# Kernel tuning notes

Hardware: AMD Instinct MI355X
Metric: run time of the kernel (lower is better)

The kernel has to match this reference:

```python
import math
import jax, jax.numpy as jnp
from jax import lax

D_MODEL = 1024
BATCH = 8
SEQ = 2048
DEPTH = 2

CTX_LEN = 256
GRID_W = 64
D_FF = 2816
N_MOD = 9
EPS = 1e-6

RWKV_HEADS = 4
RWKV_HEAD_DIM = 64
D_RWKV = RWKV_HEADS * RWKV_HEAD_DIM
DECAY_LORA = 64
AAA_LORA = 64
GATE_LORA = 128
GN_EPS = 64e-5
NORM_EPS = 1e-12
D_CONV = 256
CONV_WIDTH = 31
DIFF_HEADS = 4
DIFF_QK_DIM = 64
DIFF_V_DIM = 2 * DIFF_QK_DIM
D_DIFF = DIFF_HEADS * DIFF_V_DIM
Q_BLOCK = 128
ROPE_THETA = 10000.0
AXIS_DIM = DIFF_QK_DIM // 2
ROPE_FREQS = AXIS_DIM // 2

D_MIX = D_RWKV + D_CONV + D_DIFF
RWKV_IN = 3 * D_RWKV + 2 * DECAY_LORA + 2 * AAA_LORA + GATE_LORA
CONV_IN = 2 * D_CONV
DIFF_IN = 2 * DIFF_HEADS * 2 * DIFF_QK_DIM + D_DIFF
P_IN = RWKV_IN + CONV_IN + DIFF_IN


f32 = jnp.float32


def rmsnorm(x, g, eps=EPS):
    xf = x.astype(f32)
    y = xf * lax.rsqrt(jnp.mean(xf * xf, axis=-1, keepdims=True) + eps)
    return (y * g.astype(f32)).astype(x.dtype)


def layernorm(x, g, b, eps):
    xf = x.astype(f32)
    mu = jnp.mean(xf, axis=-1, keepdims=True)
    xc = xf - mu
    var = jnp.mean(xc * xc, axis=-1, keepdims=True)
    return (xc * lax.rsqrt(var + eps) * g.astype(f32) + b.astype(f32)).astype(x.dtype)


def modulate(h, shift, scale):
    return h * (1.0 + scale) + shift


def swiglu(h, w_in, w_out):
    gate, up = jnp.split(h @ w_in, 2, axis=-1)
    return (jax.nn.silu(gate) * up) @ w_out


def to_heads(t):
    return t.reshape(t.shape[:-1] + (RWKV_HEADS, RWKV_HEAD_DIM))


def centred_shift(f, mu_prev, mu_next):
    zero = jnp.zeros_like(f[:, :1])
    prev = jnp.concatenate([zero, f[:, :-1]], axis=1)
    nxt = jnp.concatenate([f[:, 1:], zero], axis=1)
    return f + mu_prev * (prev - f) + mu_next * (nxt - f)


def rwkv_prepare(f, mu, w0, w2, a0, a2, g2, kk_scale, ka_scale):
    b, n, _ = f.shape
    f = centred_shift(f, mu[0], mu[1])
    r = f[..., 0:D_RWKV]
    k = f[..., D_RWKV:2 * D_RWKV]
    v = f[..., 2 * D_RWKV:3 * D_RWKV]
    o = 3 * D_RWKV
    wd = f[..., o:o + 2 * DECAY_LORA].reshape(b, n, 2, DECAY_LORA)
    o = o + 2 * DECAY_LORA
    ad = f[..., o:o + 2 * AAA_LORA].reshape(b, n, 2, AAA_LORA)
    o = o + 2 * AAA_LORA
    gd = f[..., o:o + GATE_LORA]
    w_raw = w0[:, None, None, :] + jnp.einsum('bndr,drc->dbnc', jnp.tanh(wd), w2)
    decay = jnp.exp(-jnp.exp(-jax.nn.softplus(-w_raw.astype(f32)) - 0.5))
    a = jax.nn.sigmoid((a0[:, None, None, :] + jnp.einsum('bndr,drc->dbnc', ad, a2)).astype(f32))
    g = jax.nn.sigmoid(gd) @ g2
    kk = to_heads((k * kk_scale).astype(f32))
    kk = kk * lax.rsqrt(jnp.sum(kk * kk, axis=-1, keepdims=True) + NORM_EPS)
    k_dir = k.astype(f32)[None] * (1.0 + (a - 1.0) * ka_scale.astype(f32))
    return (to_heads(r.astype(f32)), to_heads(v.astype(f32)), g, to_heads(k_dir),
            to_heads(decay), -kk, kk[None] * to_heads(a))


def wkv_scan(r, decay, k, v, avec, bvec, s0, reverse):
    xs = tuple(jnp.moveaxis(t, 1, 0) for t in (r, decay, k, v, avec, bvec))

    def step(s, inp):
        r_t, w_t, k_t, v_t, a_t, b_t = inp
        sa = jnp.einsum('bhij,bhj->bhi', s, a_t)
        s = s * w_t[:, :, None, :] + sa[..., None] * b_t[:, :, None, :] + v_t[..., None] * k_t[:, :, None, :]
        y = jnp.einsum('bhij,bhj->bhi', s, r_t)
        return s, y

    s_final, ys = lax.scan(step, s0, xs, reverse=reverse)
    return jnp.moveaxis(ys, 0, 1), s_final


def rwkv_finish(y, r, k2, v, g, rk, ln_g, ln_b):
    b, n = y.shape[:2]
    yn = layernorm(y, ln_g.reshape(RWKV_HEADS, RWKV_HEAD_DIM), ln_b.reshape(RWKV_HEADS, RWKV_HEAD_DIM), GN_EPS)
    bonus = jnp.sum(r * (k2[0] + k2[1]) * rk.astype(f32), axis=-1, keepdims=True) * v
    return ((yn + bonus).reshape(b, n, D_RWKV) * g.astype(f32)).astype(g.dtype)


def conv_module(f, dw_w, dw_b, ln_g, ln_b):
    val, gate = jnp.split(f, 2, axis=-1)
    h = val * jax.nn.sigmoid(gate)
    h = lax.conv_general_dilated(h, dw_w[:, None, :].astype(h.dtype), window_strides=(1,),
                                 padding=((CONV_WIDTH // 2, CONV_WIDTH // 2),),
                                 dimension_numbers=('NWC', 'WIO', 'NWC'),
                                 feature_group_count=D_CONV) + dw_b
    return jax.nn.silu(layernorm(h, ln_g, ln_b, 1e-5))


def rope_2d_tables(n_rows):
    row = jnp.repeat(jnp.arange(n_rows, dtype=jnp.int32), GRID_W)
    col = jnp.tile(jnp.arange(GRID_W, dtype=jnp.int32), n_rows)
    inv = 1.0 / (ROPE_THETA ** (jnp.arange(ROPE_FREQS, dtype=f32) * 2.0 / AXIS_DIM))
    ang = jnp.stack([row, col], axis=-1).astype(f32)[..., None] * inv
    return jnp.cos(ang), jnp.sin(ang)


def apply_rope_2d(t, cos, sin):
    ts = t.astype(f32).reshape(t.shape[:-1] + (2, 2, ROPE_FREQS))
    t1 = ts[..., 0, :]
    t2 = ts[..., 1, :]
    cs = cos[None, :, None, None]
    sn = sin[None, :, None, None]
    out = jnp.stack([t1 * cs - t2 * sn, t2 * cs + t1 * sn], axis=-2)
    return out.reshape(t.shape).astype(t.dtype)


def diff_qkv(f):
    b, n, _ = f.shape
    hq = DIFF_HEADS * 2 * DIFF_QK_DIM
    q = f[..., 0:hq].reshape(b, n, DIFF_HEADS, 2, DIFF_QK_DIM)
    k = f[..., hq:2 * hq].reshape(b, n, DIFF_HEADS, 2, DIFF_QK_DIM)
    v = f[..., 2 * hq:].reshape(b, n, DIFF_HEADS, DIFF_V_DIM)
    return q, k, v


def diff_attend(q, k, v, lam):
    s = jnp.einsum('bqhmd,bkhmd->bhmqk', q, k).astype(f32) * (DIFF_QK_DIM ** -0.5)
    p = jax.nn.softmax(s, axis=-1)
    attn = p[:, :, 0] - lam * p[:, :, 1]
    return jnp.einsum('bhqk,bkhe->bqhe', attn.astype(v.dtype), v)


def diff_heads_out(o, norm_g, lam_init):
    b, n = o.shape[:2]
    return (rmsnorm(o, norm_g, 1e-5) * (1.0 - lam_init)).reshape(b, n, D_DIFF)


def token_mix(hx, hc, layer, w_in, w_out, mu, w0, w2, a0, a2, g2, kk_s, ka_s, rk, lnx_g, lnx_b,
              dw_w, dw_b, cln_g, cln_b, lam_vecs, dnorm_g, cos, sin, need_ctx):
    b, n, _ = hx.shape
    fx = hx @ w_in
    fc = hc @ w_in
    ax, bx, cx = fx[..., :RWKV_IN], fx[..., RWKV_IN:RWKV_IN + CONV_IN], fx[..., RWKV_IN + CONV_IN:]
    ac, bc, cc = fc[..., :RWKV_IN], fc[..., RWKV_IN:RWKV_IN + CONV_IN], fc[..., RWKV_IN + CONV_IN:]

    r_x, v_x, g_x, k_x2, w_x2, av_x, bv_x2 = rwkv_prepare(ax, mu, w0, w2, a0, a2, g2, kk_s, ka_s)
    r_c, v_c, g_c, k_c2, w_c2, av_c, bv_c2 = rwkv_prepare(ac, mu, w0, w2, a0, a2, g2, kk_s, ka_s)
    s0 = jnp.zeros((b, RWKV_HEADS, RWKV_HEAD_DIM, RWKV_HEAD_DIM), f32)
    y_cf, s_cf = wkv_scan(r_c, w_c2[0], k_c2[0], v_c, av_c, bv_c2[0], s0, False)
    y_cb, s_cb = wkv_scan(r_c, w_c2[1], k_c2[1], v_c, av_c, bv_c2[1], s0, True)
    y_xf, _ = wkv_scan(r_x, w_x2[0], k_x2[0], v_x, av_x, bv_x2[0], s_cf, False)
    y_xb, _ = wkv_scan(r_x, w_x2[1], k_x2[1], v_x, av_x, bv_x2[1], s_cb, True)
    out_a_x = rwkv_finish(y_xf + y_xb, r_x, k_x2, v_x, g_x, rk, lnx_g, lnx_b)

    out_b_x = conv_module(bx, dw_w, dw_b, cln_g, cln_b)

    lam_init = 0.8 - 0.6 * math.exp(-0.3 * layer)
    lv = lam_vecs.astype(f32)
    lam = jnp.exp(jnp.sum(lv[0] * lv[1])) - jnp.exp(jnp.sum(lv[2] * lv[3])) + lam_init
    q_x, k_x, v_xa = diff_qkv(cx)
    q_c, k_c, v_ca = diff_qkv(cc)
    q_x = apply_rope_2d(q_x, cos, sin)
    k_x = apply_rope_2d(k_x, cos, sin)
    k_all = jnp.concatenate([k_x, k_c], axis=1)
    v_all = jnp.concatenate([v_xa, v_ca], axis=1)
    nb = n // Q_BLOCK
    qb = jnp.moveaxis(q_x.reshape(b, nb, Q_BLOCK, DIFF_HEADS, 2, DIFF_QK_DIM), 1, 0)
    ob = lax.map(lambda qq: diff_attend(qq, k_all, v_all, lam), qb)
    o_x = jnp.moveaxis(ob, 0, 1).reshape(b, n, DIFF_HEADS, DIFF_V_DIM)
    out_c_x = diff_heads_out(o_x, dnorm_g, lam_init)

    out_x = jnp.concatenate([out_a_x, out_b_x, out_c_x], axis=-1) @ w_out
    if not need_ctx:
        return out_x, None
    out_a_c = rwkv_finish(y_cf + y_cb, r_c, k_c2, v_c, g_c, rk, lnx_g, lnx_b)
    out_b_c = conv_module(bc, dw_w, dw_b, cln_g, cln_b)
    out_c_c = diff_heads_out(diff_attend(q_c, k_c, v_ca, lam), dnorm_g, lam_init)
    out_c = jnp.concatenate([out_a_c, out_b_c, out_c_c], axis=-1) @ w_out
    return out_x, out_c


def setup_inputs(seed: int = 0) -> dict:
    key = jax.random.key(seed)
    ks = jax.random.split(key, 32)

    def nrm(k, shape, scale):
        return jax.random.normal(k, shape, f32) * scale

    return {
        'x': nrm(ks[0], (BATCH, SEQ, D_MODEL), 1.0),
        'c': nrm(ks[1], (BATCH, D_MODEL), 1.0),
        'ctx': nrm(ks[2], (BATCH, CTX_LEN, D_MODEL), 1.0),
        'c_ctx': nrm(ks[3], (D_MODEL,), 1.0),
        'ada_w': nrm(ks[4], (DEPTH, D_MODEL, N_MOD * D_MODEL), 0.5 * D_MODEL ** -0.5),
        'ada_b': nrm(ks[5], (DEPTH, N_MOD * D_MODEL), 0.02),
        'norm_g': 1.0 + nrm(ks[6], (DEPTH, 3, D_MODEL), 0.02),
        'ffn_w_in': nrm(ks[7], (DEPTH, 2, D_MODEL, 2 * D_FF), D_MODEL ** -0.5),
        'ffn_w_out': nrm(ks[8], (DEPTH, 2, D_FF, D_MODEL), D_FF ** -0.5),
        'mix_w_in': nrm(ks[9], (DEPTH, D_MODEL, P_IN), D_MODEL ** -0.5),
        'mix_w_out': nrm(ks[10], (DEPTH, D_MIX, D_MODEL), D_MIX ** -0.5),
        'rwkv_mu': jax.random.uniform(ks[11], (DEPTH, 2, RWKV_IN), f32, 0.0, 0.5),
# ... rest of the reference not shown
```

## Files before the change

### kernel.hip

```cpp
#include <hip/hip_runtime.h>
#include <hip/hip_bf16.h>
#include <hip/hip_cooperative_groups.h>
#include <cstdio>
namespace cg = cooperative_groups;

typedef unsigned short u16;
using bf16x8 = __attribute__((ext_vector_type(8))) short;
using s16x4 = __attribute__((ext_vector_type(4))) short;
using f32x4 = __attribute__((ext_vector_type(4))) float;
using f32x16 = __attribute__((ext_vector_type(16))) float;
#define DI __device__ __forceinline__

constexpr int D = 1024, TX = 16384, TCX = 2048, T = 18432, DFF = 2816, PINP = 3328;
constexpr int NTHR = 512;
#define MIXPROBE 0
constexpr int LDS_BYTES = 131072 + 256;
constexpr int LDS_CTL = 131072;

constexpr size_t WS_WIN = 0;
constexpr size_t WS_WOUT = WS_WIN + 2ull * 5632 * 1024 * 2;
constexpr size_t WS_MIN = WS_WOUT + 2ull * 1024 * 2816 * 2;
constexpr size_t WS_MOUT = WS_MIN + 3328ull * 1024 * 2;
constexpr size_t WS_XC = WS_MOUT + 1024ull * 1024 * 2;
constexpr size_t WS_MOD = WS_XC + 2048ull * 1024 * 4;
// ... 109 lines not shown
  float* mod = (float*)(p.ws + WS_MOD);
  for (int o = tid; o < 576; o += NTHR) {
    int m = o >> 6, ln = o & 63;
    float s = 0.f;
#pragma unroll
    for (int ww = 0; ww < 8; ++ww) s += red[(ww * 9 + m) * 64 + ln];
    mod[(size_t)(l2 * 9 + m) * 9216 + n0 + ln] = s + p.ada_b[l2 * 9216 + n0 + ln];
  }
  __syncthreads();
}

DI void misc_item(const P& p) {
  const int tid = otid();
  float* rope = (float*)(p.ws + WS_ROPE);
  for (int i = tid; i < 1024; i += NTHR) {
    int pos = i >> 4, f = i & 15;
    float inv = exp2f(-(float)f * (13.287712379549449f / 16.f));
    float ang = (float)pos * inv;
    float kq = rintf(ang * 0.15915494309189535f);
    float r = fmaf(-kq, 6.28125f, ang);
    r = fmaf(-kq, 1.9353071795864769e-3f, r);
    rope[i * 2 + 0] = cosf(r);
    rope[i * 2 + 1] = sinf(r);
  }
  if (tid < 2) {
    const float* lv = p.lam + tid * 256;
    float s1 = 0.f, s2 = 0.f;
    for (int i = 0; i < 64; ++i) { s1 += lv[i] * lv[64 + i]; s2 += lv[128 + i] * lv[192 + i]; }
    float li = 0.8f - 0.6f * expf(-0.3f * (float)tid);
    float* mf = (float*)(p.ws + WS_MISC);
    mf[tid] = expf(s1) - expf(s2) + li;
    mf[2 + tid] = li;
  }
  if (tid >= 8 && tid < 32) ((unsigned*)(p.ws + WS_MISC))[tid] = 0u;
}

DI void lora_item(const P& p, int i) {
  u16* LW = (u16*)(p.ws + WS_LORA);
  const int tid = otid();
#pragma unroll
  for (int q = 0; q < 4; ++q) {
    const int e = i * 2048 + q * NTHR + tid;
    float v;
    if (e < 131072) {
      const int e1 = e & 65535, r = e1 & 63, c = (e1 >> 6) & 255, ld = e1 >> 14;
      const float* src = e < 65536 ? p.w2 : p.a2;
      v = src[((size_t)ld * 64 + r) * 256 + c];
    } else {
      const int e1 = e - 131072, r = e1 & 127, c = (e1 >> 7) & 255, l_ = e1 >> 15;
      v = p.g2[((size_t)l_ * 128 + r) * 256 + c];
    }
    LW[e] = f2bf(v);
  }
}

DI void prep_phase(const P& p, int l) {
  const int nconv = 2816 + 1408 + 832 + 256;
  const int total = nconv + (l == 0 ? 289 + 96 : 0);
  for (int it = obid(); it < total; it += gridDim.x) {
    if (it < 2816) {
      int s = it / 1408, r = it % 1408;
      tr_tile(p.ffn_w_in + (size_t)(l * 2 + s) * 1024 * 5632, 5632, 1024, (u16*)(p.ws + WS_WIN) + (size_t)s * 5632 * 1024, r / 88, r % 88, 1);
    } else if (it < 2816 + 1408) {
      int q = it - 2816; int s = q / 704, r = q % 704;
      tr_tile(p.ffn_w_out + (size_t)(l * 2 + s) * 2816 * 1024, 1024, 2816, (u16*)(p.ws + WS_WOUT) + (size_t)s * 1024 * 2816, r / 16, r % 16, 0);
    } else if (it < 2816 + 1408 + 832) {
      int r = it - 4224;
      tr_tile(p.mix_w_in + (size_t)l * 1024 * 3200, 3200, 1024, (u16*)(p.ws + WS_MIN), r / 52, r % 52, 2);
    } else if (it < nconv) {
      int r = it - 5056;
      tr_tile(p.mix_w_out + (size_t)l * 1024 * 1024, 1024, 1024, (u16*)(p.ws + WS_MOUT), r / 16, r % 16, 0);
    } else if (it < nconv + 288) {
      mod_item(p, it - nconv);
    } else if (it == nconv + 288) {
      misc_item(p);
    } else {
      lora_item(p, it - nconv - 289);
    }
  }
}

DI void norm_phase(const P& p, int l, int gi, int si, bool first, int rows, int nslab = 0) {
  const int lane = otid() & 63, w = otid() >> 6;
  const float* modb = (const float*)(p.ws + WS_MOD);
  u16* H = (u16*)(p.ws + WS_H);
  const float* g = p.norm_g + (size_t)(l * 3 + gi) * 1024;
  const int nw = (int)gridDim.x * 8, wid = obid() * 8 + w;
  const int per = nw >> 3;
  const bool grouped = (nw & 7) == 0 && per > 0 && (2048 % per) == 0;
  const int grp = grouped ? wid / per : 0, sub = grouped ? wid - grp * per : 0;
  const int nx = grouped ? 2048 / per : 0;
  const int nsteps = grouped ? nx + ((rows > TX) ? (TCX + nw - 1) / nw : 0) : (rows + nw - 1) / nw;
  int cur_m = -1;
  f32x4 A[4], B[4];
  for (int st = 0; st < nsteps; ++st) {
    int row;
    if (!grouped) { row = st * nw + wid; if (row >= rows) break; }
    else if (st < nx) row = grp * 2048 + st * per + sub;
    else { row = TX + (st - nx) * nw + wid; if (row >= rows) break; }
    const int mrow = row < TX ? (row >> 11) : 8;
    if (mrow != cur_m) {
      const float* md = modb + (size_t)(l * 9 + mrow) * 9216;
#pragma unroll
      for (int c = 0; c < 4; ++c) {
        const int k = (c >> 1) * 512 + lane * 8 + (c & 1) * 4;
        const f32x4 g4 = *(const f32x4*)&g[k], sh = *(const f32x4*)&md[si * 1024 + k], sc = *(const f32x4*)&md[(si + 1) * 1024 + k];
        A[c] = g4 * (sc + 1.f); B[c] = sh;
      }
      cur_m = mrow;
    }
    const float* src = first ? (row < TX ? p.x + (size_t)row * D : p.ctx + (size_t)(row - TX) * D) : xrow(p, row);
    f32x4 v[4];
    const bool addsl = nslab > 0 && row >= TX;
#pragma unroll
    for (int c = 0; c < 4; ++c) v[c] = *(const f32x4*)&src[(c >> 1) * 512 + lane * 8 + (c & 1) * 4];
    if (addsl) {
      const float* sl = (const float*)(p.ws + WS_SLAB) + (size_t)(row - TX) * D;
      for (int q = 0; q < nslab; ++q) {
#pragma unroll
        for (int c = 0; c < 4; ++c) v[c] += *(const f32x4*)&sl[(size_t)q * TCX * D + (c >> 1) * 512 + lane * 8 + (c & 1) * 4];
      }
    }
    float ss = 0.f;
#pragma unroll
    for (int c = 0; c < 4; ++c) ss += v[c][0] * v[c][0] + v[c][1] * v[c][1] + v[c][2] * v[c][2] + v[c][3] * v[c][3];
    ss = wave_sum(ss);
    const float rstd = rsqrtf(ss * (1.f / 1024.f) + 1e-6f);
    float* xd = xrow(p, row);
#pragma unroll
    for (int c2 = 0; c2 < 2; ++c2) {
      const f32x4 ha = v[2 * c2] * rstd * A[2 * c2] + B[2 * c2], hb = v[2 * c2 + 1] * rstd * A[2 * c2 + 1] + B[2 * c2 + 1];
      *(uint4*)&H[(size_t)row * 1024 + c2 * 512 + lane * 8] = make_uint4(pack2(ha[0], ha[1]), pack2(ha[2], ha[3]), pack2(hb[0], hb[1]), pack2(hb[2], hb[3]));
      if (first || addsl) { *(f32x4*)&xd[c2 * 512 + lane * 8] = v[2 * c2]; *(f32x4*)&xd[c2 * 512 + lane * 8 + 4] = v[2 * c2 + 1]; }
    }
  }
}

DI void final_phase(const P& p) {
  const int lane = otid() & 63, w = otid() >> 6;
  float4 gq[4];
#pragma unroll
  for (int c = 0; c < 4; ++c) gq[c] = ((const float4*)p.final_g)[c * 64 + lane];
  for (int row = obid() * 8 + w; row < TX; row += gridDim.x * 8) {
    float* src = p.out + (size_t)row * D;
    float4 v[4];
    float ss = 0.f;
#pragma unroll
    for (int c = 0; c < 4; ++c) {
      v[c] = ((const float4*)src)[c * 64 + lane];
      ss += v[c].x * v[c].x + v[c].y * v[c].y + v[c].z * v[c].z + v[c].w * v[c].w;
    }
    ss = wave_sum(ss);
    const float rstd = rsqrtf(ss * (1.f / 1024.f) + 1e-6f);
#pragma unroll
    for (int c = 0; c < 4; ++c) {
      const float4 g4 = gq[c];
      float4 o = make_float4(v[c].x * rstd * g4.x, v[c].y * rstd * g4.y, v[c].z * rstd * g4.z, v[c].w * rstd * g4.w);
      ((float4*)src)[c * 64 + lane] = o;
    }
  }
}

#define LAS __attribute__((address_space(3)))
constexpr int BM = 256, BK = 64, HALF = 128, HTB = HALF * BK * 2;
DI int lds_byte(int r, int c) { const int st = (r >> 4) * 2 + (c >> 5), rr = r & 15, cc = c & 31, ob = rr * 64 + cc * 2; return st * 1024 + (ob ^ (((ob >> 9) & 1) << 5)); }
DI void stage_rc(int b, int& R, int& C) { const int st = b / 1024, sb = b % 1024, swz = sb ^ (((sb >> 9) & 1) << 5); R = (st >> 1) * 16 + swz / 64; C = (st & 1) * 32 + (swz % 64) / 2; }
// ... 14 lines not shown
      const int r = (int)L - nwg, tt = r / S, q = r - tt * S, nkp = nkt >> 1;
      const int kp0 = (q * nkp) / S, kp1 = ((q + 1) * nkp) / S;
      u.pm = nM + tt / nN; u.pn = tt % nN; u.k0 = 2 * kp0; u.nkt = 2 * (kp1 - kp0); u.q = q;
      return true;
    }
    int wgid = (int)L; { const int q = nwg / 8, r = nwg % 8, xcd = wgid % 8, off = wgid / 8; wgid = (xcd < r ? xcd * (q + 1) : r * (q + 1) + (xcd - r) * q) + off; }
    const int nig = 8 * nN, gid = wgid / nig, fm = gid * 8, gsz = (nM - fm) < 8 ? (nM - fm) : 8;
    u.pm = fm + ((wgid % nig) % gsz); u.pn = (wgid % nig) / gsz; u.k0 = 0; u.nkt = nkt; u.q = 0; return true;
  }
};

struct EpiSwiglu {
  static constexpr bool PERM = true;
  u16* ACT;
  DI void operator()(const f32x4 (&acc)[2][2][4][2], const Unit& u, int wr, int wc, int fr, int fq) const {
    const int row0 = u.pm * BM + wr * 64 + fr, col0 = u.pn * 128 + wc * 32 + 8 * fq;
#pragma unroll
    for (int ai = 0; ai < 2; ++ai)
#pragma unroll
      for (int m = 0; m < 4; ++m) {
        const int row = row0 + ai * HALF + m * 16;
        float v[8];
#pragma unroll
        for (int n = 0; n < 2; ++n)
#pragma unroll
          for (int e = 0; e < 4; ++e) { const float gt = acc[ai][0][m][n][e], up = acc[ai][1][m][n][e]; v[n * 4 + e] = gt * sigm(gt) * up; }
        uint4 o; o.x = pack2(v[0], v[1]); o.y = pack2(v[2], v[3]); o.z = pack2(v[4], v[5]); o.w = pack2(v[6], v[7]);
        *(uint4*)&ACT[(size_t)row * DFF + col0] = o;
      }
  }
};
struct EpiResid {
  static constexpr bool PERM = false;
  float* out; unsigned char* ws; int l, gidx, half, tail;
  DI void operator()(const f32x4 (&acc)[2][2][4][2], const Unit& u, int wr, int wc, int fr, int fq) const {
    float* xc = (float*)(ws + WS_XC); const float* mod = (const float*)(ws + WS_MOD); float* slab = (float*)(ws + WS_SLAB);
    const float sc = half ? 0.5f : 1.f;
    const int brow = u.pm * BM;
    const int mrow = brow < TX ? (brow >> 11) : 8;
    const int col0 = u.pn * BM + wc * 32 + 4 * fq;
    const float* gate = mod + (size_t)(l * 9 + mrow) * 9216 + gidx * 1024 + col0;
    f32x4 gv[2][2];
#pragma unroll
    for (int bj = 0; bj < 2; ++bj)
#pragma unroll
      for (int n = 0; n < 2; ++n) gv[bj][n] = *(const f32x4*)(gate + bj * HALF + n * 16) * sc;
    if (tail && brow >= TX) {
      float* sp0 = slab + ((size_t)u.q * TCX + (size_t)(brow - TX + wr * 64 + fr)) * D + col0;
#pragma unroll
      for (int ai = 0; ai < 2; ++ai)
#pragma unroll
        for (int m = 0; m < 4; ++m)
#pragma unroll
          for (int bj = 0; bj < 2; ++bj)
#pragma unroll
            for (int n = 0; n < 2; ++n) *(f32x4*)(sp0 + (size_t)(ai * HALF + m * 16) * D + bj * HALF + n * 16) = gv[bj][n] * acc[ai][bj][m][n];
      return;
    }
#pragma unroll
    for (int ai = 0; ai < 2; ++ai) {
      f32x4 xv[4][2][2];
      float* xp0 = (brow < TX ? out + (size_t)(brow + ai * HALF + wr * 64 + fr) * D : xc + (size_t)(brow - TX + ai * HALF + wr * 64 + fr) * D) + col0;
#pragma unroll
      for (int m = 0; m < 4; ++m)
#pragma unroll
        for (int bj = 0; bj < 2; ++bj)
#pragma unroll
          for (int n = 0; n < 2; ++n) xv[m][bj][n] = *(const f32x4*)(xp0 + (size_t)m * 16 * D + bj * HALF + n * 16);
#pragma unroll
      for (int m = 0; m < 4; ++m)
#pragma unroll
        for (int bj = 0; bj < 2; ++bj)
#pragma unroll
          for (int n = 0; n < 2; ++n) *(f32x4*)(xp0 + (size_t)m * 16 * D + bj * HALF + n * 16) = xv[m][bj][n] + gv[bj][n] * acc[ai][bj][m][n];
    }
  }
};
struct EpiMix {
  static constexpr bool PERM = false;
  unsigned char* ws;
  DI void operator()(const f32x4 (&acc)[2][2][4][2], const Unit& u, int wr, int wc, int fr, int fq) const {
    const float* rope = (const float*)(ws + WS_ROPE);
    const int brow = u.pm * BM, bcol = u.pn * BM;
    const bool isx = brow < TX;
    const int bb = isx ? (brow >> 11) : ((brow - TX) >> 8);
#pragma unroll
    for (int bj = 0; bj < 2; ++bj) {
      const int base32 = bcol + bj * HALF + wc * 32;
      if (base32 >= 3200) continue;
      if (base32 < 1664) {
        u16* dst; int ld, cb;
        if (base32 < 1152) { dst = (u16*)(ws + WS_FR); ld = 1152; cb = base32; }
        else { dst = (u16*)(ws + WS_FC); ld = 512; cb = base32 - 1152; }
#pragma unroll
        for (int ai = 0; ai < 2; ++ai)
#pragma unroll
          for (int m = 0; m < 4; ++m) {
            const int row = brow + ai * HALF + wr * 64 + m * 16 + fr;
            const uint2 q0 = make_uint2(pack2(acc[ai][bj][m][0][0], acc[ai][bj][m][0][1]), pack2(acc[ai][bj][m][0][2], acc[ai][bj][m][0][3]));
            const uint2 q1 = make_uint2(pack2(acc[ai][bj][m][1][0], acc[ai][bj][m][1][1]), pack2(acc[ai][bj][m][1][2], acc[ai][bj][m][1][3]));
            const bool od = fq & 1;
// ... 287 lines not shown
      const float kkn = k * kks[j] * rs;
      const float k0 = k * (1.f + (a0 - 1.f) * kas[j]), k1 = k * (1.f + (a1 - 1.f) * kas[j]);
      bsp += r * (k0 + k1) * rkc[j];
      o_r[j] = r; o_v[j] = v; o_a[j] = -kkn; o_w0[j] = sd0; o_w1[j] = sd1; o_k0[j] = k0; o_k1[j] = k1; o_b0[j] = kkn * a0; o_b1[j] = kkn * a1; o_g[j] = cg[j];
    }
#define PK4(a_) make_uint2(pack2(a_[0], a_[1]), pack2(a_[2], a_[3]))
    if ((nt & 1) == 0) {
      lo_[0] = PK4(o_r); lo_[1] = PK4(o_v); lo_[2] = PK4(o_a); lo_[3] = PK4(o_w0); lo_[4] = PK4(o_w1);
      lo_[5] = PK4(o_k0); lo_[6] = PK4(o_k1); lo_[7] = PK4(o_b0); lo_[8] = PK4(o_b1); lo_[9] = PK4(o_g);
    } else {
      const size_t o = (size_t)(t0 + tk) * 256 + h * 64 + (nt >> 1) * 32 + kc * 8;
#define ST8(dst, a_, li) do { const uint2 hi_ = PK4(a_); *(uint4*)&(dst)[o] = make_uint4(lo_[li].x, lo_[li].y, hi_.x, hi_.y); } while (0)
      ST8(SC + 0 * AS, o_r, 0); ST8(SC + 1 * AS, o_v, 1); ST8(SC + 2 * AS, o_a, 2); ST8(SC + 3 * AS, o_w0, 3); ST8(SC + 4 * AS, o_w1, 4);
      ST8(SC + 5 * AS, o_k0, 5); ST8(SC + 6 * AS, o_k1, 6); ST8(SC + 7 * AS, o_b0, 7); ST8(SC + 8 * AS, o_b1, 8); ST8(Gp, o_g, 9);
#undef ST8
    }
  }
  bsp += __shfl_xor(bsp, 16); bsp += __shfl_xor(bsp, 32);
#pragma unroll
  for (int pp = 0; pp < 2; ++pp) {
    const int c8 = h * 64 + pp * 32 + kc * 8;
    const f32x4 va = *(const f32x4*)&fr_[512 + c8], vb = *(const f32x4*)&fr_[512 + c8 + 4];
    float oa[4], ob2[4];
#pragma unroll
    for (int j = 0; j < 4; ++j) { oa[j] = bsp * va[j]; ob2[j] = bsp * vb[j]; }
    const uint2 l2 = PK4(oa), h2 = PK4(ob2);
    *(uint4*)&BON[(size_t)(t0 + tk) * 256 + c8] = make_uint4(l2.x, l2.y, h2.x, h2.y);
  }
#undef PK4
#undef LOADW
  __syncthreads();
}

DI void conv_item(const P& p, int l, int item, const float (&wreg)[31], const float bias) {
  float* hb = (float*)smem;
  float* ob = hb + 62 * 256;
  const int tid = otid();
  const int t0 = item * 32;
  int L, n0;
  if (t0 < TX) { L = 2048; n0 = t0 & 2047; } else { L = 256; n0 = (t0 - TX) & 255; }
  const u16* FC = (const u16*)(p.ws + WS_FC);
  const int c = tid & 255, ph = tid >> 8;
  {
    uint4 vv_[4], gg_[4];
#pragma unroll
    for (int q = 0; q < 4; ++q) {
      const int idx = q * NTHR + tid;
      const int rr = idx >> 5, cq = (idx & 31) * 8;
      const int n = n0 + rr - 15;
      const bool ok = rr < 62 && n >= 0 && n < L;
      const size_t row = ok ? (size_t)(t0 + rr - 15) : (size_t)t0;
      vv_[q] = *(const uint4*)&FC[row * 512 + cq]; gg_[q] = *(const uint4*)&FC[row * 512 + 256 + cq];
    }
#pragma unroll
    for (int q = 0; q < 4; ++q) {
      const int idx = q * NTHR + tid;
      const int rr = idx >> 5, cq = (idx & 31) * 8;
      const int n = n0 + rr - 15;
      const bool ok = n >= 0 && n < L;
      const unsigned vw[4] = {vv_[q].x, vv_[q].y, vv_[q].z, vv_[q].w}, gw[4] = {gg_[q].x, gg_[q].y, gg_[q].z, gg_[q].w};
      f32x4 h0 = {0.f, 0.f, 0.f, 0.f}, h1 = h0;
      if (ok) {
        h0[0] = blo(vw[0]) * sigm(blo(gw[0])); h0[1] = bhi(vw[0]) * sigm(bhi(gw[0])); h0[2] = blo(vw[1]) * sigm(blo(gw[1])); h0[3] = bhi(vw[1]) * sigm(bhi(gw[1]));
        h1[0] = blo(vw[2]) * sigm(blo(gw[2])); h1[1] = bhi(vw[2]) * sigm(bhi(gw[2])); h1[2] = blo(vw[3]) * sigm(blo(gw[3])); h1[3] = bhi(vw[3]) * sigm(bhi(gw[3]));
      }
      if (rr < 62) { *(f32x4*)&hb[rr * 256 + cq] = h0; *(f32x4*)&hb[rr * 256 + cq + 4] = h1; }
    }
  }
  __syncthreads();
  {
    for (int pp = 0; pp < 16; ++pp) {
      const int pos = ph * 16 + pp;
      float a = bias;
#pragma unroll
      for (int w = 0; w < 31; ++w) a += hb[(pos + w) * 256 + c] * wreg[w];
      ob[pos * 256 + c] = a;
    }
  }
  __syncthreads();
  {
    const int lane = tid & 63, w = tid >> 6;
    u16* CAT = (u16*)(p.ws + WS_H);
    const float4 g4 = *(const float4*)&p.cln_g[l * 256 + lane * 4];
    const float4 b4 = *(const float4*)&p.cln_b[l * 256 + lane * 4];
#pragma unroll
    for (int q = 0; q < 4; ++q) {
      const int pos = w * 4 + q;
      const float4 v = *(const float4*)&ob[pos * 256 + lane * 4];
      const float mu = wave_sum(v.x + v.y + v.z + v.w) * (1.f / 256.f);
      const float d0 = v.x - mu, d1 = v.y - mu, d2 = v.z - mu, d3 = v.w - mu;
      const float var = wave_sum(d0 * d0 + d1 * d1 + d2 * d2 + d3 * d3) * (1.f / 256.f);
      const float rs = rsqrtf(var + 1e-5f);
      float y0 = d0 * rs * g4.x + b4.x, y1 = d1 * rs * g4.y + b4.y, y2 = d2 * rs * g4.z + b4.z, y3 = d3 * rs * g4.w + b4.w;
      y0 *= sigm(y0); y1 *= sigm(y1); y2 *= sigm(y2); y3 *= sigm(y3);
      uint2 o; o.x = pack2(y0, y1); o.y = pack2(y2, y3);
      *(uint2*)&CAT[(size_t)(t0 + pos) * 1024 + 256 + lane * 4] = o;
    }
  }
  __syncthreads();
}

DI void prepconv_phase(const P& p, int l, int rep) {
  const int nprep = T / 32, nconv = (l == 0 ? T : TX) / 32;
  unsigned* ctr = (unsigned*)(p.ws + WS_MISC) + 12 + l + 2 * rep;
  int* slot = (int*)(smem + LDS_CTL);
  {
    float* prm = (float*)(smem + PRM_OFF);
    for (int i = otid(); i < 7 * 256; i += NTHR) {
      const int a = i >> 8, c = i & 255;
      prm[i] = a < 2 ? p.w0[(l * 2 + a) * 256 + c] : a < 4 ? p.a0[(l * 2 + (a - 2)) * 256 + c] : a == 4 ? p.kk[l * 256 + c] : a == 5 ? p.ka[l * 256 + c] : p.rk[l * 256 + c];
    }
    __syncthreads();
  }
  int it = obid();
  while (it < nprep) {
    unsigned nx = 0u;
    if (otid() == 0) nx = atomicAdd(ctr, 1u);
    if (!(rep && MIXPROBE == 4)) rwkv_prep_item(p, l, it);
    if (otid() == 0) *slot = (int)(gridDim.x + nx);
    __syncthreads();
    it = *slot;
    __syncthreads();
  }
  {
    unsigned* ctr2 = (unsigned*)(p.ws + WS_MISC) + 16 + l + 2 * rep;
    const int c = otid() & 255;
    float wreg[31];
#pragma unroll
    for (int w = 0; w < 31; ++w) wreg[w] = p.dw_w[(size_t)(l * 31 + w) * 256 + c];
    const float bias = p.dw_b[l * 256 + c];
    it = obid();
    while (it < nconv) {
      unsigned nx = 0u;
      if (otid() == 0) nx = atomicAdd(ctr2, 1u);
      if (!(rep && MIXPROBE == 3)) conv_item(p, l, it, wreg, bias);
      if (otid() == 0) *slot = (int)(gridDim.x + nx);
      __syncthreads();
      it = *slot;
      __syncthreads();
    }
  }
}

DI int scan_row(int b, int dir, int gs) {
  if (dir == 0) return gs < 256 ? TX + b * 256 + gs : b * 2048 + (gs - 256);
  return gs < 256 ? TX + b * 256 + (255 - gs) : b * 2048 + (2047 - (gs - 256));
}

DI float allred8(float v) {
  v += dppx<0xB1>(v); v += dppx<0x4E>(v); v += dppx<0x141>(v);
  return v;
}
typedef float f2 __attribute__((ext_vector_type(2)));
constexpr int SST = 320;
constexpr int SOFF_V = 16 * SST;
constexpr int SOFF_BK = SOFF_V + 512;
constexpr int SBUF = SOFF_BK + 64;
struct ScanStep { f2 a[4], w[4], r[4], b[4], k[4]; };
DI void scan_block(const P& p, int sb) {
  const int tid = otid();
  const int chain = sb >> 1, rh = sb & 1, b = chain >> 3, h = (chain >> 1) & 3, dir = chain & 1;
  float* stg = (float*)smem;
  float* ybuf = stg + 2 * SBUF;
  const u16* SC = (const u16*)(p.ws + WS_SC);
  constexpr size_t AS = (size_t)T * 256;
  const bool is_comp = tid < 256;
#define LO(u) __uint_as_float((u) << 16)
#define HI(u) __uint_as_float((u) & 0xffff0000u)
  if (is_comp) {
    const int lane = tid & 63, cw = tid >> 6, jg = lane & 7, rl = cw * 8 + (lane >> 3);
    f2 S[4];
#pragma unroll
    for (int i = 0; i < 4; ++i) S[i] = (f2){0.f, 0.f};
// ... 244 lines not shown
#undef ATT_STORE
#undef ATT_QK
#undef ATT_PV
#undef ATT_PV1
}

DI void mixer_phase(const P& p, int l, int rep) {
  if (!(rep && MIXPROBE == 1)) for (int sb = obid(); sb < 128; sb += gridDim.x) scan_block(p, sb);
  if (rep && MIXPROBE == 2) return;
  const int nitems = l == 0 ? 576 : 512;
  unsigned* ctr = (unsigned*)(p.ws + WS_MISC) + 8 + l + 2 * rep;
  int* slot = (int*)(smem + LDS_CTL);
  const int nstat = (int)gridDim.x > 128 ? (int)gridDim.x - 128 : 0;
  int it;
  if (obid() >= 128) it = obid() - 128;
  else {
    if (otid() == 0) *slot = nstat + (int)atomicAdd(ctr, 1u);
    __syncthreads();
    it = *slot;
    __syncthreads();
  }
  while (it < nitems) {
    unsigned nx = 0u;
    if (otid() == 0) nx = atomicAdd(ctr, 1u);
    attn_item(p, l, it);
    if (otid() == 0) *slot = nstat + (int)nx;
    __syncthreads();
    it = *slot;
    __syncthreads();
  }
}

DI void finish_phase(const P& p, int l, int rows) {
  const int lane = otid() & 63, w = otid() >> 6, rsel = lane >> 5, l32 = lane & 31;
  const u16* Y = (const u16*)(p.ws + WS_Y);
  const u16* Gp = (const u16*)(p.ws + WS_G);
  const u16* BON = (const u16*)(p.ws + WS_BON);
  u16* CAT = (u16*)(p.ws + WS_H);
  constexpr size_t AS = (size_t)T * 256;
  const f32x4 ga = *(const f32x4*)&p.ln_g[l * 256 + l32 * 8], gb = *(const f32x4*)&p.ln_g[l * 256 + l32 * 8 + 4];
  const f32x4 ba = *(const f32x4*)&p.ln_b[l * 256 + l32 * 8], bb = *(const f32x4*)&p.ln_b[l * 256 + l32 * 8 + 4];
  for (int row = (obid() * 8 + w) * 2 + rsel; row < rows; row += gridDim.x * 16) {
    const size_t o = (size_t)row * 256 + l32 * 8;
    const uint4 yf = *(const uint4*)&Y[o], yb = *(const uint4*)&Y[AS + o];
    const uint4 gg = *(const uint4*)&Gp[o], bo = *(const uint4*)&BON[o];
    const unsigned yfw[4] = {yf.x, yf.y, yf.z, yf.w}, ybw[4] = {yb.x, yb.y, yb.z, yb.w}, ggw[4] = {gg.x, gg.y, gg.z, gg.w}, bow[4] = {bo.x, bo.y, bo.z, bo.w};
    float y[8];
    float s = 0.f;
#pragma unroll
    for (int q = 0; q < 4; ++q) { y[2 * q] = LO(yfw[q]) + LO(ybw[q]); y[2 * q + 1] = HI(yfw[q]) + HI(ybw[q]); s += y[2 * q] + y[2 * q + 1]; }
    s = allred8(s);
    const float mu = s * (1.f / 64.f);
    float vs = 0.f;
#pragma unroll
    for (int e = 0; e < 8; ++e) { y[e] -= mu; vs += y[e] * y[e]; }
    vs = allred8(vs);
    const float rs = rsqrtf(vs * (1.f / 64.f) + 64e-5f);
    float ov[8];
#pragma unroll
    for (int q = 0; q < 4; ++q) {
      const float g0 = q < 2 ? ga[2 * q] : gb[2 * q - 4], g1 = q < 2 ? ga[2 * q + 1] : gb[2 * q - 3];
      const float b0 = q < 2 ? ba[2 * q] : bb[2 * q - 4], b1 = q < 2 ? ba[2 * q + 1] : bb[2 * q - 3];
      ov[2 * q] = (y[2 * q] * rs * g0 + b0 + LO(bow[q])) * LO(ggw[q]);
      ov[2 * q + 1] = (y[2 * q + 1] * rs * g1 + b1 + HI(bow[q])) * HI(ggw[q]);
    }
    *(uint4*)&CAT[(size_t)row * 1024 + l32 * 8] = make_uint4(pack2(ov[0], ov[1]), pack2(ov[2], ov[3]), pack2(ov[4], ov[5]), pack2(ov[6], ov[7]));
  }
}

#define XB_TMO      128
#define XB_XCNT(j)  (256  + 64 * (j))
#define XB_XSUB(j)  (1280 + 64 * (j))
#define XB_XGEN(j)  (2304 + 64 * (j))
#define XB_TOP      3328
#define XB_TOPGEN   3392
#define XB_SPIN_CAP (1u << 20)
DI unsigned xb_ld(unsigned* p) { return __hip_atomic_load(p, __ATOMIC_RELAXED, __HIP_MEMORY_SCOPE_AGENT); }
DI unsigned xb_add(unsigned* p, unsigned v) { return __hip_atomic_fetch_add(p, v, __ATOMIC_RELAXED, __HIP_MEMORY_SCOPE_AGENT); }
DI unsigned xb_xcc_id() { return (unsigned)__builtin_amdgcn_s_getreg((3 << 11) | 20) & 0xFu; }
#define XB_SPIN(cond, bar) do { unsigned _sp = 0; while (cond) { __builtin_amdgcn_s_sleep(1); \
    if ((++_sp & 255u) == 0u) { if (xb_ld(&(bar)[XB_TMO])) break; if (_sp > XB_SPIN_CAP) { atomicAdd(&(bar)[XB_TMO], 1u); break; } } } } while (0)
struct XcdBarrier { unsigned* bar; unsigned x; volatile LAS unsigned* st; };
DI XcdBarrier xcd_barrier_post(unsigned* bar, volatile LAS unsigned* st) {
  XcdBarrier b; b.bar = bar; b.x = xb_xcc_id(); b.st = st;
  if (threadIdx.x == 0) (void)xb_add(&bar[XB_XCNT(b.x)], 1u);
  return b;
}
DI void xcd_barrier_complete(unsigned* bar, unsigned x, unsigned& nloc, unsigned& nx) {
  const unsigned G = gridDim.x * gridDim.y * gridDim.z;
  unsigned sum, cnt, mine, sp = 0u;
  for (;;) {
    sum = 0u; cnt = 0u; mine = 0u;
#pragma unroll
    for (unsigned j = 0; j < 16; ++j) { const unsigned c = xb_ld(&bar[XB_XCNT(j)]); sum += c; cnt += (c > 0u) ? 1u : 0u; mine = (j == x) ? c : mine; }
    if (sum == G) break;
    __builtin_amdgcn_s_sleep(1);
    if ((++sp & 255u) == 0u) { if (xb_ld(&bar[XB_TMO])) break; if (sp > XB_SPIN_CAP) { atomicAdd(&bar[XB_TMO], 1u); break; } }
  }
  nloc = mine > 0u ? mine : 1u; nx = cnt > 0u ? cnt : 1u;
}
DI void xcd_barrier(const XcdBarrier& b) {
// ... 30 lines not shown
#define REPMASK 0
#endif
#ifndef SYNCX
#define SYNCX 0
#endif
__global__ void __launch_bounds__(NTHR) mega(P p) {
  cg::grid_group grid = cg::this_grid();
  if (p.ph_hi > 1000) grid.sync();
  volatile LAS unsigned* stw = (volatile LAS unsigned*)((LAS unsigned char*)smem + LDS_CTL + 16);
  if (threadIdx.x < 4) stw[threadIdx.x] = 0u;
  __syncthreads();
  const XcdBarrier xb = xcd_barrier_post((unsigned*)(p.ws + WS_BAR), stw);
#define GSYNC() xcd_barrier(xb)
  const u16* H = (const u16*)(p.ws + WS_H);
  const u16* ACT = (const u16*)(p.ws + WS_ACT);
  const u16* WIN = (const u16*)(p.ws + WS_WIN);
  const u16* WOUT = (const u16*)(p.ws + WS_WOUT);
  const u16* WMIN = (const u16*)(p.ws + WS_MIN);
  const u16* WMOUT = (const u16*)(p.ws + WS_MOUT);
  for (int ph = p.ph_lo; ph < p.ph_hi; ++ph) {
    if (ph == 0) {
      prep_phase(p, 0);
    } else if (ph == 25) {
      final_phase(p);
    } else {
      const int l = (ph - 1) / 12, s = (ph - 1) % 12;
      const int Mx = (l == 1) ? TX : T;
      float* xo = p.out;
      u16* ACTw = (u16*)(p.ws + WS_ACT);
      for (int rep = 0; rep < 1 + ((REPMASK >> s) & 1); ++rep) {
      switch (s) {
        case 0: if (rep == 0 && l == 1) prep_phase(p, 1); norm_phase(p, l, 0, 0, l == 0, T, (l == 1 && rep == 0) ? 8 : 0); break;
        case 1: gemm_phase(Gemm{H, WIN, T, 5632, 1024}, EpiSwiglu{ACTw}); break;
        case 2: gemm_phase(Gemm{ACT, WOUT, T, 1024, 2816}, EpiResid{xo, p.ws, l, 2, 1, 1}, TX, 8); break;
        case 3: norm_phase(p, l, 1, 3, false, T, rep == 0 ? 8 : 0); break;
        case 4: gemm_phase(Gemm{H, WMIN, T, PINP, 1024}, EpiMix{p.ws}); break;
        case 5: prepconv_phase(p, l, rep); break;
        case 6: mixer_phase(p, l, rep); break;
        case 7: finish_phase(p, l, Mx); break;
        case 8: gemm_phase(Gemm{H, WMOUT, Mx, 1024, 1024}, EpiResid{xo, p.ws, l, 5, 0, l == 0}, TX, l == 0 ? 4 : 0); break;
        case 9: norm_phase(p, l, 2, 6, false, Mx, (l == 0 && rep == 0) ? 4 : 0); break;
        case 10: gemm_phase(Gemm{H, WIN + (size_t)5632 * 1024, Mx, 5632, 1024}, EpiSwiglu{ACTw}); break;
        case 11: gemm_phase(Gemm{ACT, WOUT + (size_t)1024 * 2816, Mx, 1024, 2816}, EpiResid{xo, p.ws, l, 8, 1, l == 0}, TX, l == 0 ? 8 : 0); break;
      }
      if (rep + 1 < 1 + ((REPMASK >> s) & 1)) GSYNC();
      }
    }
    if (ph + 1 < p.ph_hi) { GSYNC(); for (int q = 0; q < SYNCX; ++q) GSYNC(); }
  }
}

extern "C" void kernel_launch(void* const* d_in, const int* in_sizes, int n_in, void* d_out, int out_size, void* d_ws,
                              size_t ws_size, hipStream_t stream) {
  static int grid = 0;
  if (grid == 0) {
    if (n_in != 29 || ws_size < WS_END) {
      fprintf(stderr, "kernel_launch: need 29 inputs and %zu bytes of ws; got %d, %zu\n", (size_t)WS_END, n_in, ws_size);
      grid = -1; return;
    }
    int dev = 0, cus = 0, per_cu = 0;
    hipGetDevice(&dev);
    hipDeviceGetAttribute(&cus, hipDeviceAttributeMultiprocessorCount, dev);
    if (hipFuncSetAttribute((const void*)mega, hipFuncAttributeMaxDynamicSharedMemorySize, LDS_BYTES) != hipSuccess) {
      fprintf(stderr, "kernel_launch: hipFuncSetAttribute failed\n"); grid = -1; return;
    }
    hipOccupancyMaxActiveBlocksPerMultiprocessor(&per_cu, (const void*)mega, NTHR, LDS_BYTES);
    if (per_cu < 1) { fprintf(stderr, "kernel_launch: occupancy query says %d blocks/CU\n", per_cu); per_cu = 1; }
    (void)hipGetLastError();
    grid = cus;
  }
  if (grid < 0) return;
  P p{};
  const float** pp = (const float**)&p;
  for (int i = 0; i < 29; ++i) pp[i] = (const float*)d_in[i];
  p.out = (float*)d_out;
  p.ws = (unsigned char*)d_ws;
// ... 7 lines not shown
```

Measured before the change: 2.942 ms.

## Skip residual copy in first norm, merge conv into prep loop, simplify finish

The first norm phase of layer 0 no longer copies the input x and ctx into the residual buffers. The residual epilogue now reads its input from a separate pointer (p.x for layer 0), and the second norm reads ctx rows straight from the input, which removes one full write of the residual stream. The depthwise conv items are folded into the same dynamic work queue as the RWKV prep items, so there is one atomic counter instead of two; conv weights are now reloaded per item. finish_phase is rewritten to process one row per wave with 4 elements per lane, where it previously did two rows per wave with 8 elements per lane.

Result: faster. 2.876 ms (-2.2%).

```diff
diff --git a/kernel.hip b/kernel.hip
--- a/kernel.hip
+++ b/kernel.hip
@@ -165,7 +165,7 @@
     mf[tid] = expf(s1) - expf(s2) + li;
     mf[2 + tid] = li;
   }
-  if (tid >= 8 && tid < 32) ((unsigned*)(p.ws + WS_MISC))[tid] = 0u;
+  if (tid >= 8 && tid < 16) ((unsigned*)(p.ws + WS_MISC))[tid] = 0u;
 }
 
 DI void lora_item(const P& p, int i) {
@@ -213,7 +213,7 @@
   }
 }
 
-DI void norm_phase(const P& p, int l, int gi, int si, bool first, int rows, int nslab = 0) {
+DI void norm_phase(const P& p, int l, int gi, int si, bool first, int rows, int nslab = 0, bool ctxin = false) {
   const int lane = otid() & 63, w = otid() >> 6;
   const float* modb = (const float*)(p.ws + WS_MOD);
   u16* H = (u16*)(p.ws + WS_H);
@@ -242,7 +242,8 @@
       }
       cur_m = mrow;
     }
-    const float* src = first ? (row < TX ? p.x + (size_t)row * D : p.ctx + (size_t)(row - TX) * D) : xrow(p, row);
+    const bool fin = first || (ctxin && row >= TX);
+    const float* src = fin ? (row < TX ? p.x + (size_t)row * D : p.ctx + (size_t)(row - TX) * D) : xrow(p, row);
     f32x4 v[4];
     const bool addsl = nslab > 0 && row >= TX;
 #pragma unroll
@@ -264,7 +265,7 @@
     for (int c2 = 0; c2 < 2; ++c2) {
       const f32x4 ha = v[2 * c2] * rstd * A[2 * c2] + B[2 * c2], hb = v[2 * c2 + 1] * rstd * A[2 * c2 + 1] + B[2 * c2 + 1];
       *(uint4*)&H[(size_t)row * 1024 + c2 * 512 + lane * 8] = make_uint4(pack2(ha[0], ha[1]), pack2(ha[2], ha[3]), pack2(hb[0], hb[1]), pack2(hb[2], hb[3]));
-      if (first || addsl) { *(f32x4*)&xd[c2 * 512 + lane * 8] = v[2 * c2]; *(f32x4*)&xd[c2 * 512 + lane * 8 + 4] = v[2 * c2 + 1]; }
+      if (addsl) { *(f32x4*)&xd[c2 * 512 + lane * 8] = v[2 * c2]; *(f32x4*)&xd[c2 * 512 + lane * 8 + 4] = v[2 * c2 + 1]; }
     }
   }
 }
@@ -345,7 +346,7 @@
 };
 struct EpiResid {
   static constexpr bool PERM = false;
-  float* out; unsigned char* ws; int l, gidx, half, tail;
+  float* out; unsigned char* ws; int l, gidx, half, tail; const float* xin;
   DI void operator()(const f32x4 (&acc)[2][2][4][2], const Unit& u, int wr, int wc, int fr, int fq) const {
     float* xc = (float*)(ws + WS_XC); const float* mod = (const float*)(ws + WS_MOD); float* slab = (float*)(ws + WS_SLAB);
     const float sc = half ? 0.5f : 1.f;
@@ -374,12 +375,13 @@
     for (int ai = 0; ai < 2; ++ai) {
       f32x4 xv[4][2][2];
       float* xp0 = (brow < TX ? out + (size_t)(brow + ai * HALF + wr * 64 + fr) * D : xc + (size_t)(brow - TX + ai * HALF + wr * 64 + fr) * D) + col0;
+      const float* rp0 = (brow < TX ? xin + (size_t)(brow + ai * HALF + wr * 64 + fr) * D : xc + (size_t)(brow - TX + ai * HALF + wr * 64 + fr) * D) + col0;
 #pragma unroll
       for (int m = 0; m < 4; ++m)
 #pragma unroll
         for (int bj = 0; bj < 2; ++bj)
 #pragma unroll
-          for (int n = 0; n < 2; ++n) xv[m][bj][n] = *(const f32x4*)(xp0 + (size_t)m * 16 * D + bj * HALF + n * 16);
+          for (int n = 0; n < 2; ++n) xv[m][bj][n] = *(const f32x4*)(rp0 + (size_t)m * 16 * D + bj * HALF + n * 16);
 #pragma unroll
       for (int m = 0; m < 4; ++m)
 #pragma unroll
@@ -733,7 +735,7 @@
   __syncthreads();
 }
 
-DI void conv_item(const P& p, int l, int item, const float (&wreg)[31], const float bias) {
+DI void conv_item(const P& p, int l, int item) {
   float* hb = (float*)smem;
   float* ob = hb + 62 * 256;
   const int tid = otid();
@@ -770,6 +772,10 @@
   }
   __syncthreads();
   {
+    float wreg[31];
+#pragma unroll
+    for (int w = 0; w < 31; ++w) wreg[w] = p.dw_w[(size_t)(l * 31 + w) * 256 + c];
+    const float bias = p.dw_b[l * 256 + c];
     for (int pp = 0; pp < 16; ++pp) {
       const int pos = ph * 16 + pp;
       float a = bias;
@@ -814,32 +820,15 @@
     __syncthreads();
   }
   int it = obid();
-  while (it < nprep) {
+  while (it < nprep + nconv) {
     unsigned nx = 0u;
     if (otid() == 0) nx = atomicAdd(ctr, 1u);
-    if (!(rep && MIXPROBE == 4)) rwkv_prep_item(p, l, it);
+    if (it < nprep) { if (!(rep && MIXPROBE == 4)) rwkv_prep_item(p, l, it); }
+    else { if (!(rep && MIXPROBE == 3)) conv_item(p, l, it - nprep); }
     if (otid() == 0) *slot = (int)(gridDim.x + nx);
     __syncthreads();
     it = *slot;
     __syncthreads();
-  }
-  {
-    unsigned* ctr2 = (unsigned*)(p.ws + WS_MISC) + 16 + l + 2 * rep;
-    const int c = otid() & 255;
-    float wreg[31];
-#pragma unroll
-    for (int w = 0; w < 31; ++w) wreg[w] = p.dw_w[(size_t)(l * 31 + w) * 256 + c];
-    const float bias = p.dw_b[l * 256 + c];
-    it = obid();
-    while (it < nconv) {
-      unsigned nx = 0u;
-      if (otid() == 0) nx = atomicAdd(ctr2, 1u);
-      if (!(rep && MIXPROBE == 3)) conv_item(p, l, it, wreg, bias);
-      if (otid() == 0) *slot = (int)(gridDim.x + nx);
-      __syncthreads();
-      it = *slot;
-      __syncthreads();
-    }
   }
 }
 
@@ -1150,41 +1139,35 @@
 }
 
 DI void finish_phase(const P& p, int l, int rows) {
-  const int lane = otid() & 63, w = otid() >> 6, rsel = lane >> 5, l32 = lane & 31;
+  const int lane = otid() & 63, w = otid() >> 6;
   const u16* Y = (const u16*)(p.ws + WS_Y);
   const u16* Gp = (const u16*)(p.ws + WS_G);
   const u16* BON = (const u16*)(p.ws + WS_BON);
   u16* CAT = (u16*)(p.ws + WS_H);
   constexpr size_t AS = (size_t)T * 256;
-  const f32x4 ga = *(const f32x4*)&p.ln_g[l * 256 + l32 * 8], gb = *(const f32x4*)&p.ln_g[l * 256 + l32 * 8 + 4];
-  const f32x4 ba = *(const f32x4*)&p.ln_b[l * 256 + l32 * 8], bb = *(const f32x4*)&p.ln_b[l * 256 + l32 * 8 + 4];
-  for (int row = (obid() * 8 + w) * 2 + rsel; row < rows; row += gridDim.x * 16) {
-    const size_t o = (size_t)row * 256 + l32 * 8;
-    const uint4 yf = *(const uint4*)&Y[o], yb = *(const uint4*)&Y[AS + o];
-    const uint4 gg = *(const uint4*)&Gp[o], bo = *(const uint4*)&BON[o];
-    const unsigned yfw[4] = {yf.x, yf.y, yf.z, yf.w}, ybw[4] = {yb.x, yb.y, yb.z, yb.w}, ggw[4] = {gg.x, gg.y, gg.z, gg.w}, bow[4] = {bo.x, bo.y, bo.z, bo.w};
-    float y[8];
-    float s = 0.f;
-#pragma unroll
-    for (int q = 0; q < 4; ++q) { y[2 * q] = LO(yfw[q]) + LO(ybw[q]); y[2 * q + 1] = HI(yfw[q]) + HI(ybw[q]); s += y[2 * q] + y[2 * q + 1]; }
-    s = allred8(s);
+  const float4 g4 = *(const float4*)&p.ln_g[l * 256 + lane * 4];
+  const float4 b4 = *(const float4*)&p.ln_b[l * 256 + lane * 4];
+  for (int row = obid() * 8 + w; row < rows; row += gridDim.x * 8) {
+    const size_t o = (size_t)row * 256 + lane * 4;
+    const uint2 yf = *(const uint2*)&Y[o], yb = *(const uint2*)&Y[AS + o];
+    const uint2 gg = *(const uint2*)&Gp[o], bo = *(const uint2*)&BON[o];
+    float y0 = LO(yf.x) + LO(yb.x), y1 = HI(yf.x) + HI(yb.x), y2 = LO(yf.y) + LO(yb.y), y3 = HI(yf.y) + HI(yb.y);
+    float s = y0 + y1 + y2 + y3;
+    s = allred16(s);
     const float mu = s * (1.f / 64.f);
-    float vs = 0.f;
-#pragma unroll
-    for (int e = 0; e < 8; ++e) { y[e] -= mu; vs += y[e] * y[e]; }
-    vs = allred8(vs);
+    y0 -= mu; y1 -= mu; y2 -= mu; y3 -= mu;
+    float vs = y0 * y0 + y1 * y1 + y2 * y2 + y3 * y3;
+    vs = allred16(vs);
     const float rs = rsqrtf(vs * (1.f / 64.f) + 64e-5f);
-    float ov[8];
-#pragma unroll
-    for (int q = 0; q < 4; ++q) {
-      const float g0 = q < 2 ? ga[2 * q] : gb[2 * q - 4], g1 = q < 2 ? ga[2 * q + 1] : gb[2 * q - 3];
-      const float b0 = q < 2 ? ba[2 * q] : bb[2 * q - 4], b1 = q < 2 ? ba[2 * q + 1] : bb[2 * q - 3];
-      ov[2 * q] = (y[2 * q] * rs * g0 + b0 + LO(bow[q])) * LO(ggw[q]);
-      ov[2 * q + 1] = (y[2 * q + 1] * rs * g1 + b1 + HI(bow[q])) * HI(ggw[q]);
-    }
-    *(uint4*)&CAT[(size_t)row * 1024 + l32 * 8] = make_uint4(pack2(ov[0], ov[1]), pack2(ov[2], ov[3]), pack2(ov[4], ov[5]), pack2(ov[6], ov[7]));
-  }
-}
+    const float o0 = (y0 * rs * g4.x + b4.x + LO(bo.x)) * LO(gg.x);
+    const float o1 = (y1 * rs * g4.y + b4.y + HI(bo.x)) * HI(gg.x);
+    const float o2 = (y2 * rs * g4.z + b4.z + LO(bo.y)) * LO(gg.y);
+    const float o3 = (y3 * rs * g4.w + b4.w + HI(bo.y)) * HI(gg.y);
+    uint2 ov; ov.x = pack2(o0, o1); ov.y = pack2(o2, o3);
+    *(uint2*)&CAT[(size_t)row * 1024 + lane * 4] = ov;
+  }
+}
+
 
 #define XB_TMO      128
 #define XB_XCNT(j)  (256  + 64 * (j))
@@ -1281,16 +1264,16 @@
       switch (s) {
         case 0: if (rep == 0 && l == 1) prep_phase(p, 1); norm_phase(p, l, 0, 0, l == 0, T, (l == 1 && rep == 0) ? 8 : 0); break;
         case 1: gemm_phase(Gemm{H, WIN, T, 5632, 1024}, EpiSwiglu{ACTw}); break;
-        case 2: gemm_phase(Gemm{ACT, WOUT, T, 1024, 2816}, EpiResid{xo, p.ws, l, 2, 1, 1}, TX, 8); break;
-        case 3: norm_phase(p, l, 1, 3, false, T, rep == 0 ? 8 : 0); break;
+        case 2: gemm_phase(Gemm{ACT, WOUT, T, 1024, 2816}, EpiResid{xo, p.ws, l, 2, 1, 1, l == 0 ? p.x : (const float*)xo}, TX, 8); break;
+        case 3: norm_phase(p, l, 1, 3, false, T, rep == 0 ? 8 : 0, l == 0); break;
         case 4: gemm_phase(Gemm{H, WMIN, T, PINP, 1024}, EpiMix{p.ws}); break;
         case 5: prepconv_phase(p, l, rep); break;
         case 6: mixer_phase(p, l, rep); break;
         case 7: finish_phase(p, l, Mx); break;
-        case 8: gemm_phase(Gemm{H, WMOUT, Mx, 1024, 1024}, EpiResid{xo, p.ws, l, 5, 0, l == 0}, TX, l == 0 ? 4 : 0); break;
+        case 8: gemm_phase(Gemm{H, WMOUT, Mx, 1024, 1024}, EpiResid{xo, p.ws, l, 5, 0, l == 0, (const float*)xo}, TX, l == 0 ? 4 : 0); break;
         case 9: norm_phase(p, l, 2, 6, false, Mx, (l == 0 && rep == 0) ? 4 : 0); break;
         case 10: gemm_phase(Gemm{H, WIN + (size_t)5632 * 1024, Mx, 5632, 1024}, EpiSwiglu{ACTw}); break;
-        case 11: gemm_phase(Gemm{ACT, WOUT + (size_t)1024 * 2816, Mx, 1024, 2816}, EpiResid{xo, p.ws, l, 8, 1, l == 0}, TX, l == 0 ? 8 : 0); break;
+        case 11: gemm_phase(Gemm{ACT, WOUT + (size_t)1024 * 2816, Mx, 1024, 2816}, EpiResid{xo, p.ws, l, 8, 1, l == 0, (const float*)xo}, TX, l == 0 ? 8 : 0); break;
       }
       if (rep + 1 < 1 + ((REPMASK >> s) & 1)) GSYNC();
       }
```
